# Kernel tuning notes

Measured on AMD Instinct MI355X. Metric: run time of the kernel, lower is better.

The kernel has to match this reference:

```python
"""Two layers of a hybrid decoder trunk with parallel head groups (Hymba-style).

Each layer is one conditioned mixer sub-layer with sandwich RMSNorm:
  (shift, scale, gate) = silu(c) @ W_ada + b_ada                       c: (BATCH, D_MODEL)
  h = RMSNorm_pre(x) * (1 + scale) + shift                             x: (BATCH, SEQ, D_MODEL)
  [x_rnn | g_rnn | x_pool | g_pool] = h @ W_in                         single combined input projection
  y_rnn  = RG-LRU(causal depthwise conv4(x_rnn)) * silu(g_rnn)         8 heads x 128
  y_pool = LayerScale(blockdiag(trailing multi-scale mean(x_pool) - x_pool)) * silu(g_pool)
                                                                       4 groups x 256, windows 2/4/8/16
  y = concat(y_rnn, y_pool) @ W_out                                    single output projection
  x = x + gate * RMSNorm_post(y)
All mixing is causal. Output: (BATCH, SEQ, D_MODEL).
"""
import jax
import jax.numpy as jnp
from jax import lax

D_MODEL = 1024
BATCH = 8
SEQ = 4096
DEPTH = 2

D_RNN = D_MODEL
D_POOL = D_MODEL
D_MIX = D_RNN + D_POOL
N_RNN_HEADS = 8
RNN_HEAD_DIM = D_RNN // N_RNN_HEADS
CONV_WIDTH = 4
LRU_C = 8.0
POOL_WINDOWS = (2, 4, 8, 16)
N_POOL_GROUPS = len(POOL_WINDOWS)
POOL_GROUP_DIM = D_POOL // N_POOL_GROUPS
NORM_EPS = 1e-6


def rmsnorm(x, g):
    xf = x.astype(jnp.float32)
    y = xf * lax.rsqrt(jnp.mean(xf * xf, axis=-1, keepdims=True) + NORM_EPS)
    return (y * g.astype(jnp.float32)).astype(x.dtype)


def causal_depthwise_conv(x, w, b):
    y = lax.conv_general_dilated(
        x, w[:, None, :].astype(x.dtype), window_strides=(1,),
        padding=[(CONV_WIDTH - 1, 0)],
        dimension_numbers=("NWC", "WIO", "NWC"),
        feature_group_count=x.shape[-1])
    return y + b


def rg_lru(x, w_a, b_a, w_x, b_x, lam):
    B, S, _ = x.shape
    xh = x.reshape(B, S, N_RNN_HEADS, RNN_HEAD_DIM)
    r = jax.nn.sigmoid(jnp.einsum("bshi,hij->bshj", xh, w_a) + b_a).reshape(B, S, D_RNN)
    i = jax.nn.sigmoid(jnp.einsum("bshi,hij->bshj", xh, w_x) + b_x).reshape(B, S, D_RNN)
    log_a = -LRU_C * r.astype(jnp.float32) * jax.nn.softplus(-lam.astype(jnp.float32))
    a = jnp.exp(log_a)
    mult = jnp.sqrt(-jnp.expm1(2.0 * log_a))
    u = mult * (i * x).astype(jnp.float32)

    def step(h, inp):
        a_t, u_t = inp
        h = a_t * h + u_t
        return h, h

    h0 = jnp.zeros((B, D_RNN), jnp.float32)
    _, hs = lax.scan(step, h0, (jnp.swapaxes(a, 0, 1), jnp.swapaxes(u, 0, 1)))
    return jnp.swapaxes(hs, 0, 1).astype(x.dtype)


def multi_scale_pool(x, w, b, scale):
    B, S, _ = x.shape
    xg = x.reshape(B, S, N_POOL_GROUPS, POOL_GROUP_DIM).astype(jnp.float32)
    cs = jnp.cumsum(xg, axis=1)
    t = jnp.arange(S)
    means = []
    for g, win in enumerate(POOL_WINDOWS):
        csg = cs[:, :, g]
        lagged = jnp.pad(csg, ((0, 0), (win, 0), (0, 0)))[:, :S]
        count = jnp.minimum(t + 1, win).astype(jnp.float32)[None, :, None]
        means.append((csg - lagged) / count)
    pooled = (jnp.stack(means, axis=2) - xg).astype(x.dtype)
    y = jnp.einsum("bsgi,gij->bsgj", pooled, w) + b
    return y.reshape(B, S, D_POOL) * scale


def setup_inputs(seed: int = 0) -> dict:
    key = jax.random.key(seed)
    ks = jax.random.split(key, 24)
    f32 = jnp.float32
    nrm = lambda k, shape, s: jax.random.normal(k, shape, f32) * s
    L = DEPTH
    x = jax.random.normal(ks[0], (BATCH, SEQ, D_MODEL), f32)
    c = jax.random.normal(ks[1], (BATCH, D_MODEL), f32)
    ada_w = nrm(ks[2], (L, D_MODEL, 3 * D_MODEL), 0.5 * D_MODEL ** -0.5)
    ada_b = nrm(ks[3], (L, 3 * D_MODEL), 0.01)
    pre_norm_g = 1.0 + nrm(ks[4], (L, D_MODEL), 0.05)
    w_in = nrm(ks[5], (L, D_MODEL, 2 * D_MIX), D_MODEL ** -0.5)
    conv_w = nrm(ks[6], (L, CONV_WIDTH, D_RNN), CONV_WIDTH ** -0.5)
    conv_b = nrm(ks[7], (L, D_RNN), 0.01)
    gate_a_w = nrm(ks[8], (L, N_RNN_HEADS, RNN_HEAD_DIM, RNN_HEAD_DIM), RNN_HEAD_DIM ** -0.5)
    gate_a_b = nrm(ks[9], (L, N_RNN_HEADS, RNN_HEAD_DIM), 0.01)
    gate_x_w = nrm(ks[10], (L, N_RNN_HEADS, RNN_HEAD_DIM, RNN_HEAD_DIM), RNN_HEAD_DIM ** -0.5)
    gate_x_b = nrm(ks[11], (L, N_RNN_HEADS, RNN_HEAD_DIM), 0.01)
    a_c = jax.random.uniform(ks[12], (L, D_RNN), f32, 0.9, 0.999)
    a0 = a_c ** (1.0 / LRU_C)
    lru_lambda = jnp.log(a0) - jnp.log1p(-a0)
    pool_w = nrm(ks[13], (L, N_POOL_GROUPS, POOL_GROUP_DIM, POOL_GROUP_DIM), POOL_GROUP_DIM ** -0.5)
    pool_b = nrm(ks[14], (L, N_POOL_GROUPS, POOL_GROUP_DIM), 0.01)
    pool_scale = jax.random.uniform(ks[15], (L, D_POOL), f32, 0.5, 1.5)
    w_out = nrm(ks[16], (L, D_MIX, D_MODEL), D_MIX ** -0.5)
    post_norm_g = 1.0 + nrm(ks[17], (L, D_MODEL), 0.05)
    return {"x": x, "c": c, "ada_w": ada_w, "ada_b": ada_b, "pre_norm_g": pre_norm_g,
            "w_in": w_in, "conv_w": conv_w, "conv_b": conv_b,
            "gate_a_w": gate_a_w, "gate_a_b": gate_a_b, "gate_x_w": gate_x_w, "gate_x_b": gate_x_b,
            "lru_lambda": lru_lambda, "pool_w": pool_w, "pool_b": pool_b, "pool_scale": pool_scale,
            "w_out": w_out, "post_norm_g": post_norm_g}


def reference(x, c, ada_w, ada_b, pre_norm_g, w_in, conv_w, conv_b,
              gate_a_w, gate_a_b, gate_x_w, gate_x_b, lru_lambda,
              pool_w, pool_b, pool_scale, w_out, post_norm_g):
    c_act = jax.nn.silu(c)
    for l in range(DEPTH):
        mod = c_act @ ada_w[l] + ada_b[l]
        shift, scale, gate = jnp.split(mod, 3, axis=-1)
        h = rmsnorm(x, pre_norm_g[l]) * (1.0 + scale[:, None, :]) + shift[:, None, :]
        proj = h @ w_in[l]
        x_rnn, g_rnn, x_pool, g_pool = jnp.split(
            proj, [D_RNN, 2 * D_RNN, 2 * D_RNN + D_POOL], axis=-1)
        u = causal_depthwise_conv(x_rnn, conv_w[l], conv_b[l])
        y_rnn = rg_lru(u, gate_a_w[l], gate_a_b[l], gate_x_w[l], gate_x_b[l],
                       lru_lambda[l]) * jax.nn.silu(g_rnn)
        y_pool = multi_scale_pool(x_pool, pool_w[l], pool_b[l], pool_scale[l]) * jax.nn.silu(g_pool)
        y = jnp.concatenate([y_rnn, y_pool], axis=-1) @ w_out[l]
        x = x + gate[:, None, :] * rmsnorm(y, post_norm_g[l])
    return x
```

## Files before the change

kernel.hip:

```cpp
#include <hip/hip_runtime.h>
#include <hip/hip_cooperative_groups.h>
#include <cstdio>
#include <cstdint>
namespace cg = cooperative_groups;
__device__ __forceinline__ int opaque_tid() { int t = threadIdx.x; asm volatile("" : "+v"(t)); return t; }
namespace pg8 {
#define PG8_LAS __attribute__((address_space(3)))
typedef unsigned short bf16_t;
typedef short bf16x8 __attribute__((ext_vector_type(8)));
typedef float f32x4 __attribute__((ext_vector_type(4)));
typedef unsigned u32x4 __attribute__((ext_vector_type(4)));
constexpr int BM = 256, BK = 64, HALF = 128, HTB = HALF * BK * 2  , STAGE_BYTES = 8 * HTB, NXCD = 8, WGM = 8;

__host__ __device__ __forceinline__ int lds_byte(int r, int c) { const int st = (r >> 4) * 2 + (c >> 5), rr = r & 15, cc = c & 31, ob = rr * 64 + cc * 2; return st * 1024 + (ob ^ (((ob >> 9) & 1) << 5)); }
__host__ __device__ __forceinline__ void stage_rc(int b, int& R, int& C) { const int st = b / 1024, sb = b % 1024, swz = sb ^ (((sb >> 9) & 1) << 5); R = (st >> 1) * 16 + swz / 64; C = (st & 1) * 32 + (swz % 64) / 2; }
__host__ __device__ __forceinline__ int perm32(int rho) { const int n = rho >> 4, i = rho & 15; return 8 * (i >> 2) + 4 * n + (i & 3); }

struct Unit { int pm, pn; };
struct Gemm { const bf16_t* A; const bf16_t* Bt; int M, N, K; };

struct StaticOrder {
    int nM, nN, nwg, G, c;
    __host__ __device__ void init(int M, int N, int G_, int c_) { nM = M / BM; nN = N / BM; nwg = nM * nN; G = G_; c = c_; }
    __host__ __device__ bool next(int i, Unit& u) const {
        const long L = (long)i * G + c; if (L >= nwg) return false;
        int wgid = (int)L; { const int q = nwg / NXCD, r = nwg % NXCD, xcd = wgid % NXCD, off = wgid / NXCD; wgid = (xcd < r ? xcd * (q + 1) : r * (q + 1) + (xcd - r) * q) + off; }
        const int nig = WGM * nN, gid = wgid / nig, fm = gid * WGM, gsz = (nM - fm) < WGM ? (nM - fm) : WGM;
        u.pm = fm + ((wgid % nig) % gsz); u.pn = (wgid % nig) / gsz; return true;
    }
    __device__ __forceinline__ void a_ready(const Unit&) const {}
    __device__ __forceinline__ void done(const Unit&) const {}
};

__device__ __forceinline__ unsigned cvt_pk_bf16(float lo, float hi) { unsigned r; asm volatile("v_cvt_pk_bf16_f32 %0, %1, %2" : "=v"(r) : "v"(lo), "v"(hi)); return r; }
typedef float f32x2 __attribute__((ext_vector_type(2)));
__device__ __forceinline__ f32x2 gelu_pk(f32x2 v) {
    const f32x2 av = __builtin_elementwise_abs(v), d = av * 0.2316418882f + 1.0f;
    f32x2 t; t.x = __builtin_amdgcn_rcpf(d.x); t.y = __builtin_amdgcn_rcpf(d.y);
    f32x2 q = t * 0.5307027145f + (-0.7265760135f); q = q * t + 0.7107068705f; q = q * t + (-0.142248368f); q = q * t + 0.127414796f; q = q * t;
    const f32x2 s = (v * v) * (-0.72134752044f);
    f32x2 e; e.x = __builtin_amdgcn_exp2f(s.x); e.y = __builtin_amdgcn_exp2f(s.y);
    const f32x2 m = v * (q * e), r = v - m;
    f32x2 o; o.x = v.x < 0.f ? m.x : r.x; o.y = v.y < 0.f ? m.y : r.y; return o;
}

template <int ACT  > struct EpiBf16 {
    static constexpr bool PERM = true, AFTER_DRAIN = false; static_assert(ACT == 0 || ACT == 1, "EpiBf16: ACT is 0 (none) or 1 (gelu_pk)");
    bf16_t* O; int ldc; const float* bias; int split_cols; size_t split_stride; float scale0;
    __device__ __forceinline__ void operator()(const f32x4 (&acc)[2][2][4][2], const Unit& u, int wr, int wc, int fr, int fq) const {
        const int row0 = u.pm * BM + wr * 64 + fr; int colt = u.pn * BM; bf16_t* base = O;
        float sc = 1.f; if (split_cols) { const int t = colt / split_cols; base += (size_t)t * split_stride; colt -= t * split_cols; if (t == 0) sc = scale0; }
        const int col0 = colt + wc * 32 + 8 * fq, bcol0 = u.pn * BM + wc * 32 + 8 * fq;
        f32x4 bv[2][2];
#pragma unroll
        for (int bj = 0; bj < 2; ++bj)
#pragma unroll
            for (int n = 0; n < 2; ++n) bv[bj][n] = bias ? *(const f32x4*)(bias + bcol0 + bj * HALF + 4 * n) : (f32x4){0.f, 0.f, 0.f, 0.f};
#pragma unroll
        for (int ai = 0; ai < 2; ++ai)
#pragma unroll
            for (int m = 0; m < 4; ++m) { bf16_t* rowp = base + (size_t)(row0 + ai * HALF + m * 16) * ldc + col0;
#pragma unroll
                for (int bj = 0; bj < 2; ++bj) { f32x4 v0 = acc[ai][bj][m][0] + bv[bj][0], v1 = acc[ai][bj][m][1] + bv[bj][1];
                    if (ACT == 1) { f32x2 a = gelu_pk((f32x2){v0[0], v0[1]}), b = gelu_pk((f32x2){v0[2], v0[3]}), c = gelu_pk((f32x2){v1[0], v1[1]}), d = gelu_pk((f32x2){v1[2], v1[3]});
                        v0 = (f32x4){a.x, a.y, b.x, b.y}; v1 = (f32x4){c.x, c.y, d.x, d.y}; }
                    v0 = v0 * sc; v1 = v1 * sc; u32x4 w; w.x = cvt_pk_bf16(v0[0], v0[1]); w.y = cvt_pk_bf16(v0[2], v0[3]); w.z = cvt_pk_bf16(v1[0], v1[1]); w.w = cvt_pk_bf16(v1[2], v1[3]);
                    *(u32x4*)(rowp + bj * HALF) = w; } }
    }
};
template <class Epi, class Sched, bool ALIGN_EPI = false, bool SP2 = false>
__device__ __forceinline__ void gemm_phase(PG8_LAS unsigned char* lds, const Gemm g, const Sched& S, const Epi& E) {
    const int tid = opaque_tid(), wid = __builtin_amdgcn_readfirstlane(tid >> 6), lane = tid & 63, wr = wid >> 2, wc = wid & 3, fr = lane & 15, fq = lane >> 4;
    const int K = g.K, nt = K / BK;
    unsigned voffA[2], voffB[2];
#pragma unroll
    for (int i = 0; i < 2; ++i) { int R, C; stage_rc(tid * 16 + i * 8192, R, C); const int Rb = Epi::PERM ? ((R & ~31) + perm32(R & 31)) : R;
        voffA[i] = (unsigned)(R * K + C) * 2u; voffB[i] = (unsigned)(Rb * K + C) * 2u; }
    const size_t kstep = (size_t)(BK * 2);
    const size_t hstep = (size_t)HALF * K * 2;
    const size_t tstep = 2 * hstep;
    const unsigned ldsw = (unsigned)wid * 1024u;
    const int aoff = lds_byte(wr * 64 + fr, fq * 8), boff = lds_byte(wc * 32 + fr, fq * 8);
#define PG8_SA(b, h) (((b) * 2 + (h)) * HTB)
#define PG8_SB(b, h) ((4 + (b) * 2 + (h)) * HTB)
#define PG8_STAGE(bufoff, gbase, voff) do { _Pragma("unroll") for (int _i = 0; _i < 2; ++_i) \
        __builtin_amdgcn_global_load_lds((const unsigned*)((const char*)(gbase) + (voff)[_i]), (PG8_LAS unsigned*)(lds + (bufoff) + ldsw + _i * 8192), 16, 0, 0); } while (0)
#define PG8_LDA(dst, b, h) do { _Pragma("unroll") for (int m = 0; m < 4; ++m) _Pragma("unroll") for (int k = 0; k < 2; ++k) dst[m][k] = *(const PG8_LAS bf16x8*)(lds + PG8_SA(b, h) + aoff + m * 2048 + k * 1024); } while (0)
#define PG8_LDB(dst, b, h) do { _Pragma("unroll") for (int n = 0; n < 2; ++n) _Pragma("unroll") for (int k = 0; k < 2; ++k) dst[n][k] = *(const PG8_LAS bf16x8*)(lds + PG8_SB(b, h) + boff + n * 2048 + k * 1024); } while (0)
#define PG8_MMA(ai, bj, At, Bt) do { __builtin_amdgcn_s_setprio(1); _Pragma("unroll") for (int m = 0; m < 4; ++m) _Pragma("unroll") for (int n = 0; n < 2; ++n) _Pragma("unroll") for (int k = 0; k < 2; ++k) \
        acc[ai][bj][m][n] = __builtin_amdgcn_mfma_f32_16x16x32_bf16(Bt[n][k], At[m][k], acc[ai][bj][m][n], 0, 0, 0); __builtin_amdgcn_s_setprio(0); } while (0)
#define PG8_WAIT_V(n) asm volatile("s_waitcnt vmcnt(" #n ")" ::: "memory")
#define PG8_WAIT_L(n) asm volatile("s_waitcnt lgkmcnt(" #n ")" ::: "memory")
#define PG8_BAR __builtin_amdgcn_s_barrier()
#define PG8_SCHED __builtin_amdgcn_sched_barrier(0)
    Unit cur, nxt; int ui = 0;
    if (!S.next(0, cur)) return;
    f32x4 acc[2][2][4][2];
#pragma unroll
    for (int a = 0; a < 2; ++a)
#pragma unroll
        for (int b = 0; b < 2; ++b)
#pragma unroll
            for (int m = 0; m < 4; ++m)
#pragma unroll
                for (int n = 0; n < 2; ++n) acc[a][b][m][n] = (f32x4){0.f, 0.f, 0.f, 0.f};
    bf16x8 At[4][2], B0[2][2], B1[2][2];
    const char* cA = (const char*)g.A + (size_t)cur.pm * tstep; const char* cB = (const char*)g.Bt + (size_t)cur.pn * tstep;
    S.a_ready(cur);
    if constexpr (SP2) {
        PG8_STAGE(PG8_SB(0, 0), cB, voffB); PG8_STAGE(PG8_SB(0, 1), cB + hstep, voffB); PG8_STAGE(PG8_SA(0, 0), cA, voffA); PG8_STAGE(PG8_SA(0, 1), cA + hstep, voffA);
        if (wr == 1) PG8_BAR;
        PG8_WAIT_V(2); PG8_BAR;
        PG8_STAGE(PG8_SB(1, 0), cB + kstep, voffB); PG8_STAGE(PG8_SA(1, 0), cA + kstep, voffA); PG8_STAGE(PG8_SB(1, 1), cB + hstep + kstep, voffB);
        PG8_WAIT_V(6); PG8_BAR;
    } else {
        PG8_STAGE(PG8_SB(0, 0), cB, voffB); PG8_STAGE(PG8_SA(0, 0), cA, voffA); PG8_STAGE(PG8_SB(0, 1), cB + hstep, voffB); PG8_STAGE(PG8_SA(0, 1), cA + hstep, voffA);
        if (wr == 1) PG8_BAR;
        PG8_WAIT_V(4); PG8_BAR;
        PG8_STAGE(PG8_SB(1, 0), cB + kstep, voffB); PG8_STAGE(PG8_SA(1, 0), cA + kstep, voffA); PG8_STAGE(PG8_SB(1, 1), cB + hstep + kstep, voffB);
        PG8_WAIT_V(6); PG8_BAR;
    }
    for (;;) {
        const bool has_next = S.next(ui + 1, nxt);
        const char* nA = has_next ? (const char*)g.A + (size_t)nxt.pm * tstep : cA; const char* nB = has_next ? (const char*)g.Bt + (size_t)nxt.pn * tstep : cB;
        for (int t = 0; t < nt; t += 2) {
            const bool last = (t == nt - 2);
            const char* a1 = cA + (size_t)(t + 1) * kstep;
            const char* a2 = last ? nA : cA + (size_t)(t + 2) * kstep; const char* b2 = last ? nB : cB + (size_t)(t + 2) * kstep;
            const char* a3 = a2 + kstep; const char* b3 = b2 + kstep;
            if (last && has_next) S.a_ready(nxt);
            if constexpr (SP2) {
            PG8_LDB(B0, 0, 0); PG8_LDB(B1, 0, 1); PG8_SCHED; PG8_LDA(At, 0, 0); PG8_STAGE(PG8_SA(1, 1), a1 + hstep, voffA);
            PG8_WAIT_V(8); PG8_WAIT_L(0); PG8_BAR; PG8_MMA(0, 0, At, B0); PG8_MMA(0, 1, At, B1); PG8_BAR; PG8_SCHED;
            PG8_LDA(At, 0, 1); PG8_STAGE(PG8_SB(0, 0), b2, voffB); PG8_STAGE(PG8_SB(0, 1), b2 + hstep, voffB); PG8_STAGE(PG8_SA(0, 0), a2, voffA);
            PG8_WAIT_V(8); PG8_WAIT_L(0); PG8_BAR; PG8_MMA(1, 0, At, B0); PG8_MMA(1, 1, At, B1); PG8_BAR; PG8_SCHED;
            PG8_LDB(B0, 1, 0); PG8_LDB(B1, 1, 1); PG8_SCHED; PG8_LDA(At, 1, 0); PG8_STAGE(PG8_SA(0, 1), a2 + hstep, voffA);
            PG8_WAIT_V(8); PG8_WAIT_L(0); PG8_BAR; PG8_MMA(0, 0, At, B0); PG8_MMA(0, 1, At, B1); PG8_BAR; PG8_SCHED;
            PG8_LDA(At, 1, 1); PG8_STAGE(PG8_SB(1, 0), b3, voffB); PG8_STAGE(PG8_SB(1, 1), b3 + hstep, voffB); PG8_STAGE(PG8_SA(1, 0), a3, voffA);
            PG8_WAIT_V(8); PG8_WAIT_L(0); PG8_BAR; PG8_MMA(1, 0, At, B0); PG8_MMA(1, 1, At, B1); PG8_BAR; PG8_SCHED;
            } else {
            PG8_LDB(B0, 0, 0); PG8_SCHED; PG8_LDA(At, 0, 0); PG8_STAGE(PG8_SA(1, 1), a1 + hstep, voffA);
            PG8_WAIT_L(8); PG8_BAR; PG8_WAIT_L(0); PG8_MMA(0, 0, At, B0); PG8_BAR; PG8_SCHED;
            PG8_LDB(B1, 0, 1); PG8_STAGE(PG8_SB(0, 0), b2, voffB);
            PG8_BAR; PG8_WAIT_L(0); PG8_MMA(0, 1, At, B1); PG8_BAR;
            PG8_LDA(At, 0, 1); PG8_STAGE(PG8_SA(0, 0), a2, voffA);
            PG8_BAR; PG8_WAIT_L(0); PG8_MMA(1, 0, At, B0); PG8_BAR; PG8_SCHED;
            PG8_STAGE(PG8_SB(0, 1), b2 + hstep, voffB);
            PG8_WAIT_V(6); PG8_BAR; PG8_MMA(1, 1, At, B1); PG8_BAR;
            PG8_LDB(B0, 1, 0); PG8_SCHED; PG8_LDA(At, 1, 0); PG8_STAGE(PG8_SA(0, 1), a2 + hstep, voffA);
            PG8_WAIT_L(8); PG8_BAR; PG8_WAIT_L(0); PG8_MMA(0, 0, At, B0); PG8_BAR; PG8_SCHED;
            PG8_LDB(B1, 1, 1); PG8_STAGE(PG8_SB(1, 0), b3, voffB);
            PG8_BAR; PG8_WAIT_L(0); PG8_MMA(0, 1, At, B1); PG8_BAR;
            PG8_LDA(At, 1, 1); PG8_STAGE(PG8_SA(1, 0), a3, voffA);
            PG8_BAR; PG8_WAIT_L(0); PG8_MMA(1, 0, At, B0); PG8_BAR; PG8_SCHED;
            PG8_STAGE(PG8_SB(1, 1), b3 + hstep, voffB);
            PG8_WAIT_V(6); PG8_BAR; PG8_MMA(1, 1, At, B1); PG8_BAR;
            }
        }
        if constexpr (ALIGN_EPI) { if (wr == 0) PG8_BAR; }
        if constexpr (!Epi::AFTER_DRAIN) { E(acc, cur, wr, wc, fr, fq); S.done(cur); }
        if (!has_next) break;
#pragma unroll
        for (int a = 0; a < 2; ++a)
#pragma unroll
            for (int b = 0; b < 2; ++b)
#pragma unroll
                for (int m = 0; m < 4; ++m)
#pragma unroll
                    for (int n = 0; n < 2; ++n) acc[a][b][m][n] = (f32x4){0.f, 0.f, 0.f, 0.f};
        cur = nxt; cA = nA; cB = nB; ++ui;
        if constexpr (ALIGN_EPI) { if (wr == 1) PG8_BAR; }
    }
    PG8_WAIT_V(0);
    if constexpr (!ALIGN_EPI) { if (wr == 0) PG8_BAR; }
    PG8_BAR;
    if constexpr (Epi::AFTER_DRAIN) { E.fused(acc, cur, wr, wc, fr, fq, lds, wid, lane); S.done(cur); }
#undef PG8_SA
#undef PG8_SB
#undef PG8_STAGE
#undef PG8_LDA
#undef PG8_LDB
#undef PG8_MMA
#undef PG8_WAIT_V
#undef PG8_WAIT_L
#undef PG8_BAR
#undef PG8_SCHED
}
}
#ifndef PG8_SP2
#define PG8_SP2 true
#endif
#ifndef PG8_ALIGN
#define PG8_ALIGN true
#endif
#ifndef MK_N_LAUNCHES
#define MK_N_LAUNCHES 1
#endif

constexpr int NB = 8, SEQ = 4096, D = 1024, T = NB * SEQ, NPROJ = 4096, DMIX = 2048;
constexpr int NPH = 10;
constexpr float EPS = 1e-6f;
constexpr size_t MiB = 1u << 20;
constexpr size_t WS_WIN = 0, WS_WOUT = 16 * MiB, WS_GW = 24 * MiB, WS_PW = 25 * MiB, WS_MOD = 26 * MiB;
constexpr size_t WS_H = 32 * MiB, WS_YCAT = 96 * MiB, WS_PROJ = 224 * MiB, WS_Y = WS_PROJ, WS_END = 480 * MiB;
constexpr size_t WS_CTL = 28 * MiB, CTL_BYTES = 16384;
constexpr int LDS_BYTES = 147456, LDS_BST_OFF = 131072 + 64;

#define LAS __attribute__((address_space(3)))
typedef unsigned short bf16;
typedef float f32x4 __attribute__((ext_vector_type(4)));
typedef float f32x2 __attribute__((ext_vector_type(2)));
typedef unsigned u32x4 __attribute__((ext_vector_type(4)));
typedef unsigned u32x2 __attribute__((ext_vector_type(2)));
typedef short bf16x8 __attribute__((ext_vector_type(8)));

struct Args { const float* in[18]; float* out; unsigned char* ws; int ph_lo, ph_hi; };

__device__ __forceinline__ unsigned pk2(float lo, float hi) { return pg8::cvt_pk_bf16(lo, hi); }
__device__ __forceinline__ float bflo(unsigned w) { return __uint_as_float(w << 16); }
__device__ __forceinline__ float bfhi(unsigned w) { return __uint_as_float(w & 0xffff0000u); }
__device__ __forceinline__ float wave_sum(float v) {
#pragma unroll
    for (int o = 1; o < 64; o <<= 1) v += __shfl_xor(v, o);
    return v;
}
__device__ __forceinline__ float sigmoidf_(float x) { return 1.0f / (1.0f + __expf(-x)); }
__device__ __forceinline__ float siluf_(float x) { return x / (1.0f + __expf(-x)); }

__device__ __forceinline__ void transpose_item(const float* W, int K, int N, bf16* WT, LAS float* scr, int item, int lane) {
    const int nblk = N / 32, kb = item / nblk, nb = item % nblk, k0 = 64 * kb, n0 = 32 * nb;
#pragma unroll 8
    for (int i = 0; i < 32; ++i) { const int kk = 2 * i + (lane >> 5); scr[kk * 33 + (lane & 31)] = W[(size_t)(k0 + kk) * N + n0 + (lane & 31)]; }
    asm volatile("s_waitcnt lgkmcnt(0)" ::: "memory");
    const int c = lane & 7;
#pragma unroll
    for (int j = 0; j < 4; ++j) { const int n = (lane >> 3) + 8 * j; const LAS float* s = scr + (8 * c) * 33 + n;
        u32x4 o; o.x = pk2(s[0 * 33], s[1 * 33]); o.y = pk2(s[2 * 33], s[3 * 33]); o.z = pk2(s[4 * 33], s[5 * 33]); o.w = pk2(s[6 * 33], s[7 * 33]);
        *(u32x4*)(WT + (size_t)(n0 + n) * K + k0 + 8 * c) = o; }
    asm volatile("s_waitcnt lgkmcnt(0)" ::: "memory");
}

__device__ __forceinline__ void phase_prep(const Args& a, LAS unsigned char* lds) {
    const int tid = opaque_tid(), lane = tid & 63, wv = tid >> 6;
    const int G = gridDim.x;
    unsigned char* ws = a.ws;
    {
        LAS float* sc = (LAS float*)lds;
        LAS float* red = (LAS float*)(lds + 32768);
        const float* c = a.in[1]; const float* ada_w = a.in[2]; const float* ada_b = a.in[3];
        float* MOD = (float*)(ws + WS_MOD);
        if ((int)blockIdx.x < 192) {
            for (int i = tid; i < 8192; i += 512) sc[i] = siluf_(c[i]);
            __syncthreads();
            for (int unit = blockIdx.x; unit < 192; unit += G) {
                const int l = unit / 96, cb = (unit % 96) * 32, cl = tid & 31, ks = tid >> 5;
                const float* wp = ada_w + (size_t)l * 1024 * 3072 + (size_t)(ks * 64) * 3072 + cb + cl;
                float acc[8];
#pragma unroll
                for (int b = 0; b < 8; ++b) acc[b] = 0.f;
#pragma unroll 4
                for (int k = 0; k < 64; ++k) { const float w = wp[(size_t)k * 3072];
#pragma unroll
                    for (int b = 0; b < 8; ++b) acc[b] += sc[b * 1024 + ks * 64 + k] * w; }
#pragma unroll
                for (int b = 0; b < 8; ++b) red[(ks * 8 + b) * 32 + cl] = acc[b];
                __syncthreads();
                if (tid < 256) { const int b = tid >> 5; float s = 0.f;
#pragma unroll
                    for (int k2 = 0; k2 < 16; ++k2) s += red[(k2 * 8 + b) * 32 + cl];
                    MOD[(l * 8 + b) * 3072 + cb + cl] = s + ada_b[l * 3072 + cb + cl]; }
                __syncthreads();
            }
        }
        __syncthreads();
    }
    {
        LAS float* scr = (LAS float*)(lds + wv * 16384);
        const int gw = blockIdx.x * 8 + wv, NGW = G * 8;
        constexpr int I_IN = (1024 / 64) * (4096 / 32), I_OUT = (2048 / 64) * (1024 / 32);
        for (int it = gw; it < 2 * (I_IN + I_OUT); it += NGW) {
            int r = it;
            if (r < 2 * I_IN) { const int l = r / I_IN; r -= l * I_IN;
                transpose_item(a.in[5] + (size_t)l * 1024 * 4096, 1024, 4096, (bf16*)(ws + WS_WIN) + (size_t)l * 4096 * 1024, scr, r, lane); }
            else { r -= 2 * I_IN; const int l = r / I_OUT; r -= l * I_OUT;
                transpose_item(a.in[16] + (size_t)l * 2048 * 1024, 2048, 1024, (bf16*)(ws + WS_WOUT) + (size_t)l * 1024 * 2048, scr, r, lane); }
        }
    }
    {
        const size_t gt = (size_t)blockIdx.x * 512 + tid, GT = (size_t)G * 512;
        bf16* GWp = (bf16*)(ws + WS_GW); bf16* PWp = (bf16*)(ws + WS_PW);
        const float* ga = a.in[8]; const float* gx = a.in[10]; const float* pw = a.in[13];
        for (size_t i = gt; i < (size_t)2 * 8 * 4 * 64 * 128; i += GT) {
            const int k = (int)(i & 127), n = (int)((i >> 7) & 63), q = (int)((i >> 13) & 3), lh = (int)(i >> 15);
            const float v = (n < 32) ? ga[((size_t)lh * 128 + k) * 128 + q * 32 + n] : gx[((size_t)lh * 128 + k) * 128 + q * 32 + n - 32];
            GWp[i] = (bf16)(pk2(v, 0.f) & 0xffffu);
        }
        for (size_t i = gt; i < (size_t)2 * 4 * 256 * 256; i += GT) {
            const int k = (int)(i & 255), n = (int)((i >> 8) & 255), lg = (int)(i >> 16);
            const float v = pw[((size_t)lg * 256 + k) * 256 + n];
            PWp[i] = (bf16)(pk2(v, 0.f) & 0xffffu);
        }
    }
}

constexpr int RPW = 4;
__device__ __forceinline__ void phase_h0(const Args& a) {
    const int tid = opaque_tid(), lane = tid & 63, wv = tid >> 6;
    const int gw = blockIdx.x * 8 + wv, NGW = gridDim.x * 8;
    const float* x = a.in[0]; const float* g = a.in[4]; const float* MOD = (const float*)(a.ws + WS_MOD);
    bf16* H = (bf16*)(a.ws + WS_H);
    for (int m0 = gw * RPW; m0 < T; m0 += NGW * RPW) {
        f32x4 v[RPW][4];
#pragma unroll
        for (int r = 0; r < RPW; ++r) { const f32x4* xr = (const f32x4*)(x + (size_t)(m0 + r) * D) + lane;
#pragma unroll
            for (int j = 0; j < 4; ++j) v[r][j] = __builtin_nontemporal_load(xr + 64 * j); }
        const int b = m0 >> 12;
        const float* sh = MOD + (size_t)b * 3072; const float* scl = sh + 1024;
#pragma unroll
        for (int r = 0; r < RPW; ++r) {
            float ss = 0.f;
#pragma unroll
            for (int j = 0; j < 4; ++j) ss += (v[r][j].x * v[r][j].x + v[r][j].y * v[r][j].y) + (v[r][j].z * v[r][j].z + v[r][j].w * v[r][j].w);
            const float rstd = 1.0f / sqrtf(wave_sum(ss) * (1.0f / D) + EPS);
            u32x2* o = (u32x2*)(H + (size_t)(m0 + r) * D) + lane;
#pragma unroll
            for (int j = 0; j < 4; ++j) { const int col = 4 * lane + 256 * j;
                const f32x4 gg = *(const f32x4*)(g + col), s4 = *(const f32x4*)(scl + col), h4 = *(const f32x4*)(sh + col);
                const f32x4 rr = v[r][j] * rstd * gg * (s4 + 1.0f) + h4;
                u32x2 w; w.x = pk2(rr.x, rr.y); w.y = pk2(rr.z, rr.w); o[64 * j] = w; }
        }
    }
}

__device__ __forceinline__ void phase_post(const Args& a, int l) {
    const int tid = opaque_tid(), lane = tid & 63, wv = tid >> 6;
    const int gw = blockIdx.x * 8 + wv, NGW = gridDim.x * 8;
    const float* xin = (l == 0) ? a.in[0] : a.out; float* out = a.out;
    const bf16* Y = (const bf16*)(a.ws + WS_Y); bf16* H = (bf16*)(a.ws + WS_H);
    const float* MOD = (const float*)(a.ws + WS_MOD);
    const float* gpost = a.in[17] + l * D; const float* gpre = a.in[4] + (l + 1) * D;
    for (int m0 = gw * RPW; m0 < T; m0 += NGW * RPW) {
        f32x4 xv[RPW][4]; u32x2 yw[RPW][4];
#pragma unroll
        for (int r = 0; r < RPW; ++r) { const f32x4* xr = (const f32x4*)(xin + (size_t)(m0 + r) * D) + lane; const u32x2* yr = (const u32x2*)(Y + (size_t)(m0 + r) * D) + lane;
#pragma unroll
            for (int j = 0; j < 4; ++j) { xv[r][j] = xr[64 * j]; yw[r][j] = yr[64 * j]; } }
        const int b = m0 >> 12;
        const float* gate = MOD + (size_t)(l * 8 + b) * 3072 + 2048;
        const float* sh = MOD + (size_t)(8 + b) * 3072; const float* scl = sh + 1024;
#pragma unroll
        for (int r = 0; r < RPW; ++r) {
            f32x4 yv[4]; float ss = 0.f;
#pragma unroll
            for (int j = 0; j < 4; ++j) { const u32x2 w = yw[r][j]; yv[j] = (f32x4){bflo(w.x), bfhi(w.x), bflo(w.y), bfhi(w.y)};
                ss += (yv[j].x * yv[j].x + yv[j].y * yv[j].y) + (yv[j].z * yv[j].z + yv[j].w * yv[j].w); }
            const float rstd = 1.0f / sqrtf(wave_sum(ss) * (1.0f / D) + EPS);
            float ss2 = 0.f;
#pragma unroll
            for (int j = 0; j < 4; ++j) { const int col = 4 * lane + 256 * j;
                const f32x4 gp = *(const f32x4*)(gpost + col), gt = *(const f32x4*)(gate + col);
                const f32x4 xn = xv[r][j] + gt * (yv[j] * rstd * gp);
                xv[r][j] = xn;
                if (l == 0) *((f32x4*)(out + (size_t)(m0 + r) * D + col)) = xn;
                else __builtin_nontemporal_store(xn, (f32x4*)(out + (size_t)(m0 + r) * D + col));
                ss2 += (xn.x * xn.x + xn.y * xn.y) + (xn.z * xn.z + xn.w * xn.w); }
            if (l == 0) {
                const float rstd2 = 1.0f / sqrtf(wave_sum(ss2) * (1.0f / D) + EPS);
                u32x2* o = (u32x2*)(H + (size_t)(m0 + r) * D) + lane;
#pragma unroll
                for (int j = 0; j < 4; ++j) { const int col = 4 * lane + 256 * j;
                    const f32x4 gg = *(const f32x4*)(gpre + col), s4 = *(const f32x4*)(scl + col), h4 = *(const f32x4*)(sh + col);
                    const f32x4 rr = xv[r][j] * rstd2 * gg * (s4 + 1.0f) + h4;
                    u32x2 w; w.x = pk2(rr.x, rr.y); w.y = pk2(rr.z, rr.w); o[64 * j] = w; }
            }
        }
    }
}
#define XB_TMO      128
#define XB_XCNT(j)  (256  + 64 * (j))
#define XB_XSUB(j)  (1280 + 64 * (j))
#define XB_XGEN(j)  (2304 + 64 * (j))
#define XB_TOP      3328
#define XB_TOPGEN   3392
#define XCD_BAR_WORDS 3456
#define XB_SPIN_CAP (1u << 18)

__device__ __forceinline__ unsigned xb_ld(unsigned* p)              { return __hip_atomic_load(p, __ATOMIC_RELAXED, __HIP_MEMORY_SCOPE_AGENT); }
__device__ __forceinline__ unsigned xb_add(unsigned* p, unsigned v) { return __hip_atomic_fetch_add(p, v, __ATOMIC_RELAXED, __HIP_MEMORY_SCOPE_AGENT); }
__device__ __forceinline__ unsigned xb_xcc_id() { return (unsigned)__builtin_amdgcn_s_getreg((3 << 11) | 20) & 0xFu; }
#define XB_SPIN(cond, bar) do { unsigned _sp = 0; while (cond) { __builtin_amdgcn_s_sleep(1); \
    if ((++_sp & 255u) == 0u) { if (xb_ld(&(bar)[XB_TMO])) break; if (_sp > XB_SPIN_CAP) { atomicAdd(&(bar)[XB_TMO], 1u); break; } } } } while (0)

struct XcdBarrier {
    unsigned* bar; unsigned x;
    volatile LAS unsigned* st;
};

__device__ __forceinline__ XcdBarrier xcd_barrier_post(unsigned* bar, volatile LAS unsigned* st) {
    XcdBarrier b; b.bar = bar; b.x = xb_xcc_id(); b.st = st;
    if (threadIdx.x == 0) (void)xb_add(&bar[XB_XCNT(b.x)], 1u);
    return b;
}
__device__ __forceinline__ void xcd_barrier_complete(unsigned* bar, unsigned x, unsigned& nloc, unsigned& nx) {
    const unsigned G = gridDim.x * gridDim.y * gridDim.z;
    unsigned sum, cnt, mine, sp = 0u;
    for (;;) {
        sum = 0u; cnt = 0u; mine = 0u;
#pragma unroll
        for (unsigned j = 0; j < 16; ++j) { const unsigned c = xb_ld(&bar[XB_XCNT(j)]); sum += c; cnt += (c > 0u) ? 1u : 0u; mine = (j == x) ? c : mine; }
        if (sum == G) break;
        __builtin_amdgcn_s_sleep(1);
        if ((++sp & 255u) == 0u) { if (xb_ld(&bar[XB_TMO])) break; if (sp > XB_SPIN_CAP) { atomicAdd(&bar[XB_TMO], 1u); break; } }
    }
    nloc = mine > 0u ? mine : 1u; nx = cnt > 0u ? cnt : 1u;
}

__device__ __forceinline__ void xcd_barrier(const XcdBarrier& b) {
    asm volatile("s_waitcnt vmcnt(0)" ::: "memory");
    __syncthreads();
    if (threadIdx.x == 0) {
        unsigned* bar = b.bar;
        __builtin_amdgcn_s_waitcnt(0);
        unsigned nloc = b.st[0], nx = b.st[1];
        if (nloc == 0u) { xcd_barrier_complete(bar, b.x, nloc, nx); b.st[0] = nloc; b.st[1] = nx; }
        const unsigned old = xb_add(&bar[XB_XSUB(b.x)], 1u);
        const unsigned gen = old / nloc;
        if (old + 1u == (gen + 1u) * nloc) {
            __builtin_amdgcn_fence(__ATOMIC_RELEASE, "agent");
            asm volatile("s_waitcnt vmcnt(0)" ::: "memory");
            const unsigned og = xb_add(&bar[XB_TOP], 1u);
            const unsigned tg = og / nx;
            if (og + 1u == (tg + 1u) * nx) xb_add(&bar[XB_TOPGEN], 1u);
            else XB_SPIN(xb_ld(&bar[XB_TOPGEN]) == tg, bar);
            __builtin_amdgcn_fence(__ATOMIC_ACQUIRE, "agent");
            xb_add(&bar[XB_XGEN(b.x)], 1u);
            asm volatile("s_waitcnt vmcnt(0)" ::: "memory");
        } else {
            XB_SPIN(xb_ld(&bar[XB_XGEN(b.x)]) == gen, bar);
            __builtin_amdgcn_fence(__ATOMIC_ACQUIRE, "agent");
            asm volatile("s_waitcnt vmcnt(0)" ::: "memory");
        }
    }
    __syncthreads();
}

#define LDS_BARRIER() do { asm volatile("s_waitcnt lgkmcnt(0)" ::: "memory"); __builtin_amdgcn_s_barrier(); asm volatile("" ::: "memory"); } while (0)
constexpr int XROW = 272;
constexpr int CROW = 132;
constexpr int R_XT = 0, R_UT = 35840, R_AT = 70656, R_VT = 87552, R_EP = 104448, R_CWT = 105472, R_WG = 108032;
__device__ __forceinline__ float fast_sigmoid(float x) { return __builtin_amdgcn_rcpf(1.0f + __builtin_amdgcn_exp2f(-1.4426950408889634f * x)); }
__device__ __forceinline__ void rnn_unit(const Args& a, int l, int u, LAS unsigned char* lds) {
    const int tid = opaque_tid(), lane = tid & 63, wv = tid >> 6, fr = lane & 15, fq = lane >> 4;
    const int xcd = u & 7, jj = u >> 3, q = jj & 3, bh = (jj >> 2) * 8 + xcd, b = bh >> 3, h = bh & 7;
    const bf16* PROJ = (const bf16*)(a.ws + WS_PROJ); bf16* YCAT = (bf16*)(a.ws + WS_YCAT);
    const bf16* xr_base = PROJ + (size_t)(b * SEQ) * NPROJ + h * 128;
    const bf16* gr_base = PROJ + (size_t)(b * SEQ) * NPROJ + 1024 + h * 128 + q * 32;
    bf16* y_base = YCAT + (size_t)(b * SEQ) * DMIX + h * 128 + q * 32;
    LAS unsigned char* XT = lds + R_XT; LAS unsigned char* UT = lds + R_UT;
    LAS float* AT = (LAS float*)(lds + R_AT); LAS float* VT = (LAS float*)(lds + R_VT);
    LAS float* EP = (LAS float*)(lds + R_EP);
    LAS unsigned char* WG = lds + R_WG;
    {
        const bf16* gw = (const bf16*)(a.ws + WS_GW) + (size_t)((l * 8 + h) * 4 + q) * 64 * 128;
#pragma unroll
        for (int i = 0; i < 2; ++i) { const int id = tid + 512 * i, row = id >> 4, cc = id & 15; *(LAS u32x4*)(WG + row * XROW + cc * 16) = *(const u32x4*)(gw + row * 128 + cc * 8); }
    }
    const int ck = tid & 15, tg = tid >> 4;
    LAS float* CWT = (LAS float*)(lds + R_CWT);
    for (int i = tid; i < 640; i += 512) { const int r = i >> 7, c = i & 127;
        CWT[i] = (r < 4) ? a.in[6][(size_t)l * 4 * 1024 + r * 1024 + h * 128 + c] : a.in[7][(size_t)l * 1024 + h * 128 + c]; }
    if (tid < 96) {
        const int r = tid >> 5, c = tid & 31, ch = h * 128 + q * 32 + c; float v;
        if (r == 0) v = a.in[9][l * 1024 + ch];
        else if (r == 1) v = a.in[11][l * 1024 + ch];
        else v = 8.0f * 1.4426950408889634f * log1pf(expf(-a.in[12][l * 1024 + ch]));
        EP[r * 32 + c] = v;
    }
    u32x4 pf[4], pfh = (u32x4){0u, 0u, 0u, 0u};
#pragma unroll
    for (int i = 0; i < 4; ++i) { const int id = tid + 512 * i, row = id >> 4, cc = id & 15; pf[i] = *(const u32x4*)(xr_base + (size_t)row * NPROJ + cc * 8); }
    const int sc_ci = lane >> 4, sc_sg = lane & 15, sc_c = wv * 4 + sc_ci;
    float hcar = 0.f;
#pragma unroll
    for (int i = 0; i < 4; ++i) { const int id = tid + 512 * i, row = id >> 4, cc = id & 15; *(LAS u32x4*)(XT + (3 + row) * XROW + cc * 16) = pf[i]; }
    if (tid < 48) *(LAS u32x4*)(XT + (tid >> 4) * XROW + (tid & 15) * 16) = pfh;
    for (int tile = 0; tile < SEQ / 128; ++tile) {
        const int t0 = tile * 128;
        LDS_BARRIER();
        {
            const int t0n = (tile + 1 < SEQ / 128) ? t0 + 128 : t0;
#pragma unroll
            for (int i = 0; i < 4; ++i) { const int id = tid + 512 * i, row = id >> 4, cc = id & 15; pf[i] = *(const u32x4*)(xr_base + (size_t)(t0n + row) * NPROJ + cc * 8); }
            if (tid < 48) pfh = *(const u32x4*)(xr_base + (size_t)(t0n - 3 + (tid >> 4)) * NPROJ + (tid & 15) * 8);
        }
        unsigned short gpre[8];
#pragma unroll
        for (int j = 0; j < 8; ++j) gpre[j] = gr_base[(size_t)(t0 + sc_sg * 8 + j) * NPROJ + sc_c];
        {
            f32x2 o[4][4], cw[4][4];
            {
                const f32x4 b0 = *(const LAS f32x4*)(CWT + 4 * 128 + ck * 8), b1 = *(const LAS f32x4*)(CWT + 4 * 128 + ck * 8 + 4);
#pragma unroll
                for (int i = 0; i < 4; ++i) { o[i][0] = (f32x2){b0.x, b0.y}; o[i][1] = (f32x2){b0.z, b0.w}; o[i][2] = (f32x2){b1.x, b1.y}; o[i][3] = (f32x2){b1.z, b1.w}; }
            }
#pragma unroll
            for (int k = 0; k < 4; ++k) { const f32x4 w0 = *(const LAS f32x4*)(CWT + k * 128 + ck * 8), w1 = *(const LAS f32x4*)(CWT + k * 128 + ck * 8 + 4);
                cw[k][0] = (f32x2){w0.x, w0.y}; cw[k][1] = (f32x2){w0.z, w0.w}; cw[k][2] = (f32x2){w1.x, w1.y}; cw[k][3] = (f32x2){w1.z, w1.w}; }
#pragma unroll
            for (int r = 0; r < 7; ++r) {
                const u32x4 w = *(const LAS u32x4*)(XT + (tg * 4 + r) * XROW + ck * 16);
                const f32x2 xv[4] = {(f32x2){bflo(w.x), bfhi(w.x)}, (f32x2){bflo(w.y), bfhi(w.y)}, (f32x2){bflo(w.z), bfhi(w.z)}, (f32x2){bflo(w.w), bfhi(w.w)}};
#pragma unroll
                for (int i = 0; i < 4; ++i) { const int k = r - i; if (k >= 0 && k < 4) {
#pragma unroll
                    for (int e = 0; e < 4; ++e) o[i][e] = __builtin_elementwise_fma(cw[k][e], xv[e], o[i][e]); } }
            }
#pragma unroll
            for (int i = 0; i < 4; ++i) { u32x4 w; w.x = pk2(o[i][0].x, o[i][0].y); w.y = pk2(o[i][1].x, o[i][1].y); w.z = pk2(o[i][2].x, o[i][2].y); w.w = pk2(o[i][3].x, o[i][3].y);
                *(LAS u32x4*)(UT + (tg * 4 + i) * XROW + ck * 16) = w; }
        }
        LDS_BARRIER();
        {
            f32x4 acc[4];
#pragma unroll
            for (int nb = 0; nb < 4; ++nb) acc[nb] = (f32x4){0.f, 0.f, 0.f, 0.f};
#pragma unroll
            for (int kb = 0; kb < 4; ++kb) { const bf16x8 uf = *(const LAS bf16x8*)(UT + (wv * 16 + fr) * XROW + kb * 64 + fq * 16);
#pragma unroll
                for (int nb = 0; nb < 4; ++nb) acc[nb] = __builtin_amdgcn_mfma_f32_16x16x32_bf16(*(const LAS bf16x8*)(WG + (nb * 16 + fr) * XROW + kb * 64 + fq * 16), uf, acc[nb], 0, 0, 0); }
            const int tk = wv * 16 + fr;
#pragma unroll
            for (int nb2 = 0; nb2 < 2; ++nb2) {
                const int c0 = nb2 * 16 + 4 * fq;
                const u32x2 uw = *(const LAS u32x2*)(UT + tk * XROW + (q * 32 + c0) * 2);
                const f32x4 uu = (f32x4){bflo(uw.x), bfhi(uw.x), bflo(uw.y), bfhi(uw.y)};
                const f32x4 ra = acc[nb2] + *(const LAS f32x4*)(EP + c0), rx = acc[nb2 + 2] + *(const LAS f32x4*)(EP + 32 + c0), sp8 = *(const LAS f32x4*)(EP + 64 + c0);
#pragma unroll
                for (int e = 0; e < 4; ++e) { const float r = fast_sigmoid(ra[e]), ig = fast_sigmoid(rx[e]);
                    const float av = __builtin_amdgcn_exp2f(-r * sp8[e]);
                    const float m2 = fmaxf(__builtin_fmaf(-av, av, 1.0f), 0.f);
                    AT[(c0 + e) * CROW + tk] = av; VT[(c0 + e) * CROW + tk] = __builtin_amdgcn_sqrtf(m2) * (ig * uu[e]); }
            }
        }
        LDS_BARRIER();
        {
            const f32x4 a0 = *(const LAS f32x4*)(AT + sc_c * CROW + sc_sg * 8), a1 = *(const LAS f32x4*)(AT + sc_c * CROW + sc_sg * 8 + 4);
            const f32x4 v0 = *(const LAS f32x4*)(VT + sc_c * CROW + sc_sg * 8), v1 = *(const LAS f32x4*)(VT + sc_c * CROW + sc_sg * 8 + 4);
            const float av[8] = {a0.x, a0.y, a0.z, a0.w, a1.x, a1.y, a1.z, a1.w}, vv[8] = {v0.x, v0.y, v0.z, v0.w, v1.x, v1.y, v1.z, v1.w};
            float hl[8], pp[8]; float hcur = 0.f, pcur = 1.f;
#pragma unroll
            for (int j = 0; j < 8; ++j) { hcur = __builtin_fmaf(av[j], hcur, vv[j]); pcur *= av[j]; hl[j] = hcur; pp[j] = pcur; }
            float P = pcur, H = hcur;
#pragma unroll
            for (int d = 1; d < 16; d <<= 1) { const float Pp = __shfl_up(P, d, 16), Hp = __shfl_up(H, d, 16); if (sc_sg >= d) { H = __builtin_fmaf(P, Hp, H); P *= Pp; } }
            float Pe = __shfl_up(P, 1, 16), He = __shfl_up(H, 1, 16); if (sc_sg == 0) { Pe = 1.f; He = 0.f; }
            const float carry = __builtin_fmaf(Pe, hcar, He);
            const float hend = __builtin_fmaf(P, hcar, H);
            hcar = __shfl(hend, 15, 16);
#pragma unroll
            for (int j = 0; j < 8; ++j) { const float hv = __builtin_fmaf(pp[j], carry, hl[j]); unsigned gw_ = gpre[j]; asm volatile("" : "+v"(gw_)); const float gv = __uint_as_float(gw_ << 16);
                const float yv = hv * gv * fast_sigmoid(gv);
                y_base[(size_t)(t0 + sc_sg * 8 + j) * DMIX + sc_c] = (bf16)(pk2(yv, 0.f) & 0xffffu); }
        }
#pragma unroll
        for (int i = 0; i < 4; ++i) { const int id = tid + 512 * i, row = id >> 4, cc = id & 15; *(LAS u32x4*)(XT + (3 + row) * XROW + cc * 16) = pf[i]; }
        if (tid < 48) *(LAS u32x4*)(XT + (tid >> 4) * XROW + (tid & 15) * 16) = pfh;
    }
    LDS_BARRIER();
}

constexpr int PROW = 528;
constexpr int R_XP = 0, R_PT = 42240;
__device__ __forceinline__ void pool_units(const Args& a, int l, int u, LAS unsigned char* lds) {
    const int tid = opaque_tid(), lane = tid & 63, wv = tid >> 6, fr = lane & 15, fq = lane >> 4;
    const int g = u & 3, bi = u >> 2, win = 2 << g;
    const bf16* PROJ = (const bf16*)(a.ws + WS_PROJ); bf16* YCAT = (bf16*)(a.ws + WS_YCAT);
    LAS unsigned char* XP = lds + R_XP; LAS unsigned char* PT = lds + R_PT;
    const bf16* pw = (const bf16*)(a.ws + WS_PW) + (size_t)(l * 4 + g) * 256 * 256;
    bf16x8 Wf[2][8];
#pragma unroll
    for (int nb = 0; nb < 2; ++nb)
#pragma unroll
        for (int kb = 0; kb < 8; ++kb) Wf[nb][kb] = *(const bf16x8*)(pw + (size_t)(wv * 32 + nb * 16 + fr) * 256 + kb * 32 + fq * 8);
    f32x4 pb[2], ps[2];
#pragma unroll
    for (int nb = 0; nb < 2; ++nb) { const int n = wv * 32 + nb * 16 + 4 * fq;
        pb[nb] = *(const f32x4*)(a.in[14] + (size_t)l * 1024 + g * 256 + n); ps[nb] = *(const f32x4*)(a.in[15] + (size_t)l * 1024 + g * 256 + n); }
    const int ck = tid & 31, tg = tid >> 5;
    u32x4 pf[5];
    {
        const int tile = bi * 8, b = tile >> 6, t0 = (tile & 63) * 64;
        const bf16* xp_base = PROJ + (size_t)(b * SEQ) * NPROJ + 2048 + g * 256;
#pragma unroll
        for (int i = 0; i < 5; ++i) { const int id = tid + 512 * i, row = id >> 5, cc = id & 31, t = t0 - 16 + row;
            const u32x4 v = *(const u32x4*)(xp_base + (size_t)(t < 0 ? 0 : t) * NPROJ + cc * 8); pf[i] = (t < 0) ? (u32x4){0u, 0u, 0u, 0u} : v; }
    }
#pragma unroll
    for (int i = 0; i < 5; ++i) { const int id = tid + 512 * i, row = id >> 5, cc = id & 31; *(LAS u32x4*)(XP + row * PROW + cc * 16) = pf[i]; }
    for (int it = 0; it < 8; ++it) {
        const int tile = bi * 8 + it, b = tile >> 6, t0 = (tile & 63) * 64;
        const bf16* gp_base = PROJ + (size_t)(b * SEQ) * NPROJ + 3072 + g * 256;
        bf16* y_base = YCAT + (size_t)(b * SEQ) * DMIX + 1024 + g * 256;
        LDS_BARRIER();
        {
            const int tile2 = bi * 8 + ((it + 1 < 8) ? it + 1 : it), b2 = tile2 >> 6, t02 = (tile2 & 63) * 64;
            const bf16* xp_base = PROJ + (size_t)(b2 * SEQ) * NPROJ + 2048 + g * 256;
#pragma unroll
            for (int i = 0; i < 5; ++i) { const int id = tid + 512 * i, row = id >> 5, cc = id & 31, t = t02 - 16 + row;
                const u32x4 v = *(const u32x4*)(xp_base + (size_t)(t < 0 ? 0 : t) * NPROJ + cc * 8); pf[i] = (t < 0) ? (u32x4){0u, 0u, 0u, 0u} : v; }
        }
        u32x2 gp[4][2];
#pragma unroll
        for (int tb = 0; tb < 4; ++tb)
#pragma unroll
            for (int nb = 0; nb < 2; ++nb) gp[tb][nb] = *(const u32x2*)(gp_base + (size_t)(t0 + tb * 16 + fr) * NPROJ + wv * 32 + nb * 16 + 4 * fq);
        {
            float s[8];
#pragma unroll
            for (int e = 0; e < 8; ++e) s[e] = 0.f;
            const int r0 = tg * 4 + 16;
            for (int r = r0 - win + 1; r < r0; ++r) { const u32x4 w = *(const LAS u32x4*)(XP + r * PROW + ck * 16);
                s[0] += bflo(w.x); s[1] += bfhi(w.x); s[2] += bflo(w.y); s[3] += bfhi(w.y); s[4] += bflo(w.z); s[5] += bfhi(w.z); s[6] += bflo(w.w); s[7] += bfhi(w.w); }
#pragma unroll
            for (int i = 0; i < 4; ++i) {
                const u32x4 w = *(const LAS u32x4*)(XP + (r0 + i) * PROW + ck * 16);
                const float xv[8] = {bflo(w.x), bfhi(w.x), bflo(w.y), bfhi(w.y), bflo(w.z), bfhi(w.z), bflo(w.w), bfhi(w.w)};
                const int t = t0 + tg * 4 + i; const float inv = __builtin_amdgcn_rcpf((float)((t + 1 < win) ? (t + 1) : win));
                float p[8];
#pragma unroll
                for (int e = 0; e < 8; ++e) { s[e] += xv[e]; p[e] = __builtin_fmaf(s[e], inv, -xv[e]); }
                u32x4 o; o.x = pk2(p[0], p[1]); o.y = pk2(p[2], p[3]); o.z = pk2(p[4], p[5]); o.w = pk2(p[6], p[7]);
                *(LAS u32x4*)(PT + (tg * 4 + i) * PROW + ck * 16) = o;
                const u32x4 wo = *(const LAS u32x4*)(XP + (r0 + i - win + 1) * PROW + ck * 16);
                s[0] -= bflo(wo.x); s[1] -= bfhi(wo.x); s[2] -= bflo(wo.y); s[3] -= bfhi(wo.y); s[4] -= bflo(wo.z); s[5] -= bfhi(wo.z); s[6] -= bflo(wo.w); s[7] -= bfhi(wo.w);
            }
        }
        LDS_BARRIER();
#pragma unroll
        for (int tb = 0; tb < 4; ++tb) {
            f32x4 acc[2] = {(f32x4){0.f, 0.f, 0.f, 0.f}, (f32x4){0.f, 0.f, 0.f, 0.f}};
#pragma unroll
            for (int kb = 0; kb < 8; ++kb) { const bf16x8 pfm = *(const LAS bf16x8*)(PT + (tb * 16 + fr) * PROW + kb * 64 + fq * 16);
#pragma unroll
                for (int nb = 0; nb < 2; ++nb) acc[nb] = __builtin_amdgcn_mfma_f32_16x16x32_bf16(Wf[nb][kb], pfm, acc[nb], 0, 0, 0); }
            const int t = t0 + tb * 16 + fr;
#pragma unroll
            for (int nb = 0; nb < 2; ++nb) { const int n = wv * 32 + nb * 16 + 4 * fq;
                const u32x2 gw2 = gp[tb][nb];
                const f32x4 gv = (f32x4){bflo(gw2.x), bfhi(gw2.x), bflo(gw2.y), bfhi(gw2.y)};
                f32x4 r = (acc[nb] + pb[nb]) * ps[nb];
#pragma unroll
                for (int e = 0; e < 4; ++e) r[e] *= gv[e] * fast_sigmoid(gv[e]);
                u32x2 o; o.x = pk2(r.x, r.y); o.y = pk2(r.z, r.w);
                *(u32x2*)(y_base + (size_t)t * DMIX + n) = o; }
        }
#pragma unroll
        for (int i = 0; i < 5; ++i) { const int id = tid + 512 * i, row = id >> 5, cc = id & 31; *(LAS u32x4*)(XP + row * PROW + cc * 16) = pf[i]; }
    }
    LDS_BARRIER();
}

__device__ __forceinline__ void phase_mixer(const Args& a, int l, LAS unsigned char* lds) {
#ifndef MK_MIX
#define MK_MIX 3
#endif
#ifndef MK_DBL_RNN
#define MK_DBL_RNN 0
#endif
#ifndef MK_DBL_POOL
#define MK_DBL_POOL 0
#endif
    for (int rep = 0; rep < 1 + ((l == 0) ? MK_DBL_RNN : 0); ++rep) for (int u = blockIdx.x; u < 256; u += gridDim.x) rnn_unit(a, l, u, lds);
    for (int rep = 0; rep < 1 + ((l == 0) ? MK_DBL_POOL : 0); ++rep) for (int u = blockIdx.x; u < 256; u += gridDim.x) pool_units(a, l, u, lds);
}
#ifndef MK_DBL_PH
#define MK_DBL_PH -1
#endif
#ifndef MK_MASK
#define MK_MASK 63
#endif
__global__ void __launch_bounds__(512, 2) mk_fwd(Args a) {
    extern __shared__ __attribute__((aligned(16))) unsigned char lds_raw[];
    LAS unsigned char* lds = (LAS unsigned char*)lds_raw;
    cg::grid_group grid = cg::this_grid();
    volatile LAS unsigned* bst = (volatile LAS unsigned*)(lds + LDS_BST_OFF);
    if (threadIdx.x < 4) bst[threadIdx.x] = 0u;
    __syncthreads();
    XcdBarrier xbar = xcd_barrier_post((unsigned*)(a.ws + WS_CTL), bst);
#define GRID_BAR() do { if (a.ph_hi - a.ph_lo > 64) grid.sync(); else xcd_barrier(xbar); } while (0)
    for (int ph = a.ph_lo; ph < a.ph_hi; ++ph) {
#if MK_DBL_PH >= 0
      for (int rep = 0; rep < ((ph == MK_DBL_PH) ? 2 : 1); ++rep) {
        if (rep) GRID_BAR();
#endif
        if (ph == 0) { if (MK_MASK & 1) phase_prep(a, lds); }
        else if (ph == 1) { if (MK_MASK & 2) phase_h0(a); }
        else {
            const int l = (ph - 2) >> 2, sub = (ph - 2) & 3;
            if (sub == 0) { if (MK_MASK & 4) {
                pg8::Gemm g{(const pg8::bf16_t*)(a.ws + WS_H), (const pg8::bf16_t*)(a.ws + WS_WIN) + (size_t)l * NPROJ * D, T, NPROJ, D};
                pg8::StaticOrder S; S.init(T, NPROJ, gridDim.x, (int)blockIdx.x);
                pg8::EpiBf16<0> E{(pg8::bf16_t*)(a.ws + WS_PROJ), NPROJ, nullptr, 0, 0, 1.f};
                pg8::gemm_phase<pg8::EpiBf16<0>, pg8::StaticOrder, PG8_ALIGN, PG8_SP2>(lds, g, S, E); }
            } else if (sub == 1) {
                if (MK_MASK & 8) phase_mixer(a, l, lds);
            } else if (sub == 2) { if (MK_MASK & 16) {
                pg8::Gemm g{(const pg8::bf16_t*)(a.ws + WS_YCAT), (const pg8::bf16_t*)(a.ws + WS_WOUT) + (size_t)l * D * DMIX, T, D, DMIX};
                pg8::StaticOrder S; S.init(T, D, gridDim.x, (int)blockIdx.x);
                pg8::EpiBf16<0> E{(pg8::bf16_t*)(a.ws + WS_Y), D, nullptr, 0, 0, 1.f};
                pg8::gemm_phase<pg8::EpiBf16<0>, pg8::StaticOrder, PG8_ALIGN, PG8_SP2>(lds, g, S, E); }
            } else {
                if (MK_MASK & 32) phase_post(a, l);
            }
        }
#if MK_DBL_PH >= 0
      }
#endif
        if (ph + 1 < a.ph_hi) GRID_BAR();
    }
}

extern "C" void kernel_launch(void* const* d_in, const int* in_sizes, int n_in, void* d_out, int out_size, void* d_ws, size_t ws_size, hipStream_t stream) {
    static int grid = 0;
    if (grid == 0) {
        if (n_in != 18 || in_sizes[0] != T * D || out_size != T * D || ws_size < WS_END) {
            fprintf(stderr, "kernel_launch: unexpected shapes (n_in %d, in0 %d, out %d, ws %zu); nothing launched\n", n_in, n_in > 0 ? in_sizes[0] : -1, out_size, ws_size); grid = -1; return; }
        int dev = 0, cus = 0, per_cu = 0;
        if (hipGetDevice(&dev) != hipSuccess || hipDeviceGetAttribute(&cus, hipDeviceAttributeMultiprocessorCount, dev) != hipSuccess) { grid = -1; return; }
        if (hipFuncSetAttribute((const void*)mk_fwd, hipFuncAttributeMaxDynamicSharedMemorySize, LDS_BYTES) != hipSuccess) { fprintf(stderr, "kernel_launch: hipFuncSetAttribute failed\n"); grid = -1; return; }
        if (hipOccupancyMaxActiveBlocksPerMultiprocessor(&per_cu, (const void*)mk_fwd, 512, LDS_BYTES) != hipSuccess || per_cu < 1) { fprintf(stderr, "kernel_launch: occupancy query says %d blocks per CU\n", per_cu); per_cu = 1; }
        (void)hipGetLastError();
        grid = cus;
    }
    if (grid < 0) return;
    Args a{};
    for (int i = 0; i < 18; ++i) a.in[i] = (const float*)d_in[i];
    a.out = (float*)d_out; a.ws = (unsigned char*)d_ws;
    if (hipMemsetAsync((char*)d_ws + WS_CTL, 0, CTL_BYTES, stream) != hipSuccess) { fprintf(stderr, "kernel_launch: memset of the barrier words failed\n"); return; }
#if MK_N_LAUNCHES == 1
    a.ph_lo = 0; a.ph_hi = NPH;
    void* args[] = {&a};
    const hipError_t e = hipLaunchCooperativeKernel((const void*)mk_fwd, dim3(grid), dim3(512), args, LDS_BYTES, stream);
    if (e != hipSuccess) fprintf(stderr, "kernel_launch: cooperative launch failed: %s (grid %d)\n", hipGetErrorString(e), grid);
#else
    for (int ph = 0; ph < NPH; ++ph) {
        a.ph_lo = ph; a.ph_hi = ph + 1;
        hipLaunchKernelGGL(mk_fwd, dim3(grid), dim3(512), LDS_BYTES, stream, a);
    }
#endif
}
```

Before: 1.438 ms.

## Prefetch gate tiles, use DPP scans, vectorize weight transposes, disable packed fp32

The RNN and pool mixers now load the next tile's gate values one iteration ahead into registers instead of loading them per tile. The 16-lane scan uses DPP row shifts and bpermute in place of shuffles, and the weight transposes in prep use vectorized tile loads. It also turns off packed-fp32 codegen, swaps in custom barrier and shuffle helpers, raises one unroll factor and replaces one LDS barrier with a waitcnt. The extra prefetch registers could reduce occupancy, and dropping that barrier may risk a race.

After: 1.423 ms. Within noise of the previous version (-1.1%).

```diff
diff --git a/kernel.hip b/kernel.hip
--- a/kernel.hip
+++ b/kernel.hip
@@ -4,6 +4,16 @@
 #include <cstdint>
 namespace cg = cooperative_groups;
 __device__ __forceinline__ int opaque_tid() { int t = threadIdx.x; asm volatile("" : "+v"(t)); return t; }
+#if defined(__HIP_DEVICE_COMPILE__)
+#pragma clang attribute push (__attribute__((target("no-packed-fp32-ops"))), apply_to = function)
+#endif
+__device__ __forceinline__ float u2f(unsigned x) { return __builtin_bit_cast(float, x); }
+__device__ __forceinline__ float i2f(int x) { return __builtin_bit_cast(float, x); }
+__device__ __forceinline__ int f2i(float x) { return __builtin_bit_cast(int, x); }
+__device__ __forceinline__ int lane_id_() { return (int)__builtin_amdgcn_mbcnt_hi(~0u, __builtin_amdgcn_mbcnt_lo(~0u, 0u)); }
+__device__ __forceinline__ float shfl_xor_(float v, int o) { return i2f(__builtin_amdgcn_ds_bpermute((lane_id_() ^ o) << 2, f2i(v))); }
+__device__ __forceinline__ float row_last_(float v) { return i2f(__builtin_amdgcn_ds_bpermute((lane_id_() | 15) << 2, f2i(v))); }
+__device__ __forceinline__ void sync_threads_() { __builtin_amdgcn_fence(__ATOMIC_RELEASE, "workgroup"); __builtin_amdgcn_s_barrier(); __builtin_amdgcn_fence(__ATOMIC_ACQUIRE, "workgroup"); }
 namespace pg8 {
 #define PG8_LAS __attribute__((address_space(3)))
 typedef unsigned short bf16_t;
@@ -202,7 +212,7 @@
 constexpr float EPS = 1e-6f;
 constexpr size_t MiB = 1u << 20;
 constexpr size_t WS_WIN = 0, WS_WOUT = 16 * MiB, WS_GW = 24 * MiB, WS_PW = 25 * MiB, WS_MOD = 26 * MiB;
-constexpr size_t WS_H = 32 * MiB, WS_YCAT = 96 * MiB, WS_PROJ = 224 * MiB, WS_Y = WS_PROJ, WS_END = 480 * MiB;
+constexpr size_t WS_H = 32 * MiB, WS_YCAT = 96 * MiB, WS_PROJ = 224 * MiB, WS_Y = WS_PROJ, WS_U = WS_H, WS_END = 480 * MiB;
 constexpr size_t WS_CTL = 28 * MiB, CTL_BYTES = 16384;
 constexpr int LDS_BYTES = 147456, LDS_BST_OFF = 131072 + 64;
 
@@ -217,27 +227,35 @@
 struct Args { const float* in[18]; float* out; unsigned char* ws; int ph_lo, ph_hi; };
 
 __device__ __forceinline__ unsigned pk2(float lo, float hi) { return pg8::cvt_pk_bf16(lo, hi); }
-__device__ __forceinline__ float bflo(unsigned w) { return __uint_as_float(w << 16); }
-__device__ __forceinline__ float bfhi(unsigned w) { return __uint_as_float(w & 0xffff0000u); }
+__device__ __forceinline__ float bflo(unsigned w) { return u2f(w << 16); }
+__device__ __forceinline__ float bfhi(unsigned w) { return u2f(w & 0xffff0000u); }
 __device__ __forceinline__ float wave_sum(float v) {
 #pragma unroll
-    for (int o = 1; o < 64; o <<= 1) v += __shfl_xor(v, o);
+    for (int o = 1; o < 64; o <<= 1) v += shfl_xor_(v, o);
     return v;
 }
 __device__ __forceinline__ float sigmoidf_(float x) { return 1.0f / (1.0f + __expf(-x)); }
 __device__ __forceinline__ float siluf_(float x) { return x / (1.0f + __expf(-x)); }
 
-__device__ __forceinline__ void transpose_item(const float* W, int K, int N, bf16* WT, LAS float* scr, int item, int lane) {
-    const int nblk = N / 32, kb = item / nblk, nb = item % nblk, k0 = 64 * kb, n0 = 32 * nb;
-#pragma unroll 8
-    for (int i = 0; i < 32; ++i) { const int kk = 2 * i + (lane >> 5); scr[kk * 33 + (lane & 31)] = W[(size_t)(k0 + kk) * N + n0 + (lane & 31)]; }
+__device__ __forceinline__ void transpose_tile(const float* W, int K, int N, bf16* WT, LAS float* scr, int k0, int n0, int drow, int lane) {
+    {
+        f32x4 v[8];
+#pragma unroll
+        for (int i = 0; i < 8; ++i) v[i] = *(const f32x4*)(W + (size_t)(k0 + (lane >> 3) + 8 * i) * N + n0 + (lane & 7) * 4);
+#pragma unroll
+        for (int i = 0; i < 8; ++i) { LAS float* d = scr + ((lane >> 3) + 8 * i) * 33 + (lane & 7) * 4; d[0] = v[i].x; d[1] = v[i].y; d[2] = v[i].z; d[3] = v[i].w; }
+    }
     asm volatile("s_waitcnt lgkmcnt(0)" ::: "memory");
     const int c = lane & 7;
 #pragma unroll
     for (int j = 0; j < 4; ++j) { const int n = (lane >> 3) + 8 * j; const LAS float* s = scr + (8 * c) * 33 + n;
         u32x4 o; o.x = pk2(s[0 * 33], s[1 * 33]); o.y = pk2(s[2 * 33], s[3 * 33]); o.z = pk2(s[4 * 33], s[5 * 33]); o.w = pk2(s[6 * 33], s[7 * 33]);
-        *(u32x4*)(WT + (size_t)(n0 + n) * K + k0 + 8 * c) = o; }
+        *(u32x4*)(WT + (size_t)(drow + n) * K + k0 + 8 * c) = o; }
     asm volatile("s_waitcnt lgkmcnt(0)" ::: "memory");
+}
+__device__ __forceinline__ void transpose_item(const float* W, int K, int N, bf16* WT, LAS float* scr, int item, int lane) {
+    const int nblk = N / 32, kb = item / nblk, nb = item % nblk;
+    transpose_tile(W, K, N, WT, scr, 64 * kb, 32 * nb, 32 * nb, lane);
 }
 
 __device__ __forceinline__ void phase_prep(const Args& a, LAS unsigned char* lds) {
@@ -251,28 +269,28 @@
         float* MOD = (float*)(ws + WS_MOD);
         if ((int)blockIdx.x < 192) {
             for (int i = tid; i < 8192; i += 512) sc[i] = siluf_(c[i]);
-            __syncthreads();
+            sync_threads_();
             for (int unit = blockIdx.x; unit < 192; unit += G) {
                 const int l = unit / 96, cb = (unit % 96) * 32, cl = tid & 31, ks = tid >> 5;
                 const float* wp = ada_w + (size_t)l * 1024 * 3072 + (size_t)(ks * 64) * 3072 + cb + cl;
                 float acc[8];
 #pragma unroll
                 for (int b = 0; b < 8; ++b) acc[b] = 0.f;
-#pragma unroll 4
+#pragma unroll 16
                 for (int k = 0; k < 64; ++k) { const float w = wp[(size_t)k * 3072];
 #pragma unroll
                     for (int b = 0; b < 8; ++b) acc[b] += sc[b * 1024 + ks * 64 + k] * w; }
 #pragma unroll
                 for (int b = 0; b < 8; ++b) red[(ks * 8 + b) * 32 + cl] = acc[b];
-                __syncthreads();
+                sync_threads_();
                 if (tid < 256) { const int b = tid >> 5; float s = 0.f;
 #pragma unroll
                     for (int k2 = 0; k2 < 16; ++k2) s += red[(k2 * 8 + b) * 32 + cl];
                     MOD[(l * 8 + b) * 3072 + cb + cl] = s + ada_b[l * 3072 + cb + cl]; }
-                __syncthreads();
+                sync_threads_();
             }
         }
-        __syncthreads();
+        sync_threads_();
     }
     {
         LAS float* scr = (LAS float*)(lds + wv * 16384);
@@ -287,18 +305,14 @@
         }
     }
     {
-        const size_t gt = (size_t)blockIdx.x * 512 + tid, GT = (size_t)G * 512;
+        LAS float* scr = (LAS float*)(lds + wv * 16384);
+        const int gw = blockIdx.x * 8 + wv, NGW = G * 8;
         bf16* GWp = (bf16*)(ws + WS_GW); bf16* PWp = (bf16*)(ws + WS_PW);
-        const float* ga = a.in[8]; const float* gx = a.in[10]; const float* pw = a.in[13];
-        for (size_t i = gt; i < (size_t)2 * 8 * 4 * 64 * 128; i += GT) {
-            const int k = (int)(i & 127), n = (int)((i >> 7) & 63), q = (int)((i >> 13) & 3), lh = (int)(i >> 15);
-            const float v = (n < 32) ? ga[((size_t)lh * 128 + k) * 128 + q * 32 + n] : gx[((size_t)lh * 128 + k) * 128 + q * 32 + n - 32];
-            GWp[i] = (bf16)(pk2(v, 0.f) & 0xffffu);
-        }
-        for (size_t i = gt; i < (size_t)2 * 4 * 256 * 256; i += GT) {
-            const int k = (int)(i & 255), n = (int)((i >> 8) & 255), lg = (int)(i >> 16);
-            const float v = pw[((size_t)lg * 256 + k) * 256 + n];
-            PWp[i] = (bf16)(pk2(v, 0.f) & 0xffffu);
+        for (int it = NGW - 1 - gw; it < 512; it += NGW) {
+            if (it < 256) { const int lh = it >> 4, r = it & 15, gate = r >> 3, kb = (r >> 2) & 1, q = r & 3;
+                transpose_tile((gate ? a.in[10] : a.in[8]) + (size_t)lh * 128 * 128, 128, 128, GWp + (size_t)lh * 4 * 64 * 128, scr, 64 * kb, 32 * q, q * 64 + gate * 32, lane); }
+            else { const int r = it - 256, lg = r >> 5, kb = (r >> 3) & 3, nb = r & 7;
+                transpose_tile(a.in[13] + (size_t)lg * 256 * 256, 256, 256, PWp + (size_t)lg * 256 * 256, scr, 64 * kb, 32 * nb, 32 * nb, lane); }
         }
     }
 }
@@ -322,7 +336,7 @@
             float ss = 0.f;
 #pragma unroll
             for (int j = 0; j < 4; ++j) ss += (v[r][j].x * v[r][j].x + v[r][j].y * v[r][j].y) + (v[r][j].z * v[r][j].z + v[r][j].w * v[r][j].w);
-            const float rstd = 1.0f / sqrtf(wave_sum(ss) * (1.0f / D) + EPS);
+            const float rstd = 1.0f / __builtin_sqrtf(wave_sum(ss) * (1.0f / D) + EPS);
             u32x2* o = (u32x2*)(H + (size_t)(m0 + r) * D) + lane;
 #pragma unroll
             for (int j = 0; j < 4; ++j) { const int col = 4 * lane + 256 * j;
@@ -355,7 +369,7 @@
 #pragma unroll
             for (int j = 0; j < 4; ++j) { const u32x2 w = yw[r][j]; yv[j] = (f32x4){bflo(w.x), bfhi(w.x), bflo(w.y), bfhi(w.y)};
                 ss += (yv[j].x * yv[j].x + yv[j].y * yv[j].y) + (yv[j].z * yv[j].z + yv[j].w * yv[j].w); }
-            const float rstd = 1.0f / sqrtf(wave_sum(ss) * (1.0f / D) + EPS);
+            const float rstd = 1.0f / __builtin_sqrtf(wave_sum(ss) * (1.0f / D) + EPS);
             float ss2 = 0.f;
 #pragma unroll
             for (int j = 0; j < 4; ++j) { const int col = 4 * lane + 256 * j;
@@ -366,7 +380,7 @@
                 else __builtin_nontemporal_store(xn, (f32x4*)(out + (size_t)(m0 + r) * D + col));
                 ss2 += (xn.x * xn.x + xn.y * xn.y) + (xn.z * xn.z + xn.w * xn.w); }
             if (l == 0) {
-                const float rstd2 = 1.0f / sqrtf(wave_sum(ss2) * (1.0f / D) + EPS);
+                const float rstd2 = 1.0f / __builtin_sqrtf(wave_sum(ss2) * (1.0f / D) + EPS);
                 u32x2* o = (u32x2*)(H + (size_t)(m0 + r) * D) + lane;
 #pragma unroll
                 for (int j = 0; j < 4; ++j) { const int col = 4 * lane + 256 * j;
@@ -390,7 +404,7 @@
 __device__ __forceinline__ unsigned xb_add(unsigned* p, unsigned v) { return __hip_atomic_fetch_add(p, v, __ATOMIC_RELAXED, __HIP_MEMORY_SCOPE_AGENT); }
 __device__ __forceinline__ unsigned xb_xcc_id() { return (unsigned)__builtin_amdgcn_s_getreg((3 << 11) | 20) & 0xFu; }
 #define XB_SPIN(cond, bar) do { unsigned _sp = 0; while (cond) { __builtin_amdgcn_s_sleep(1); \
-    if ((++_sp & 255u) == 0u) { if (xb_ld(&(bar)[XB_TMO])) break; if (_sp > XB_SPIN_CAP) { atomicAdd(&(bar)[XB_TMO], 1u); break; } } } } while (0)
+    if ((++_sp & 255u) == 0u) { if (xb_ld(&(bar)[XB_TMO])) break; if (_sp > XB_SPIN_CAP) { xb_add(&(bar)[XB_TMO], 1u); break; } } } } while (0)
 
 struct XcdBarrier {
     unsigned* bar; unsigned x;
@@ -411,14 +425,14 @@
         for (unsigned j = 0; j < 16; ++j) { const unsigned c = xb_ld(&bar[XB_XCNT(j)]); sum += c; cnt += (c > 0u) ? 1u : 0u; mine = (j == x) ? c : mine; }
         if (sum == G) break;
         __builtin_amdgcn_s_sleep(1);
-        if ((++sp & 255u) == 0u) { if (xb_ld(&bar[XB_TMO])) break; if (sp > XB_SPIN_CAP) { atomicAdd(&bar[XB_TMO], 1u); break; } }
+        if ((++sp & 255u) == 0u) { if (xb_ld(&bar[XB_TMO])) break; if (sp > XB_SPIN_CAP) { xb_add(&bar[XB_TMO], 1u); break; } }
     }
     nloc = mine > 0u ? mine : 1u; nx = cnt > 0u ? cnt : 1u;
 }
 
 __device__ __forceinline__ void xcd_barrier(const XcdBarrier& b) {
     asm volatile("s_waitcnt vmcnt(0)" ::: "memory");
-    __syncthreads();
+    sync_threads_();
     if (threadIdx.x == 0) {
         unsigned* bar = b.bar;
         __builtin_amdgcn_s_waitcnt(0);
@@ -442,13 +456,16 @@
             asm volatile("s_waitcnt vmcnt(0)" ::: "memory");
         }
     }
-    __syncthreads();
+    sync_threads_();
 }
 
 #define LDS_BARRIER() do { asm volatile("s_waitcnt lgkmcnt(0)" ::: "memory"); __builtin_amdgcn_s_barrier(); asm volatile("" ::: "memory"); } while (0)
 constexpr int XROW = 272;
 constexpr int CROW = 132;
 constexpr int R_XT = 0, R_UT = 35840, R_AT = 70656, R_VT = 87552, R_EP = 104448, R_CWT = 105472, R_WG = 108032;
+template <int D> __device__ __forceinline__ float dpp_row_shr(float old, float src) {
+    return i2f(__builtin_amdgcn_update_dpp(f2i(old), f2i(src), 0x110 | D, 0xf, 0xf, false)); }
+__device__ __forceinline__ float softplus_small_(float e) { return (e < 0.03f) ? e * (1.0f + e * (-0.5f + e * (0.33333334f + e * (-0.25f + e * 0.2f)))) : __builtin_logf(1.0f + e); }
 __device__ __forceinline__ float fast_sigmoid(float x) { return __builtin_amdgcn_rcpf(1.0f + __builtin_amdgcn_exp2f(-1.4426950408889634f * x)); }
 __device__ __forceinline__ void rnn_unit(const Args& a, int l, int u, LAS unsigned char* lds) {
     const int tid = opaque_tid(), lane = tid & 63, wv = tid >> 6, fr = lane & 15, fq = lane >> 4;
@@ -474,7 +491,7 @@
         const int r = tid >> 5, c = tid & 31, ch = h * 128 + q * 32 + c; float v;
         if (r == 0) v = a.in[9][l * 1024 + ch];
         else if (r == 1) v = a.in[11][l * 1024 + ch];
-        else v = 8.0f * 1.4426950408889634f * log1pf(expf(-a.in[12][l * 1024 + ch]));
+        else v = 8.0f * 1.4426950408889634f * softplus_small_(__builtin_expf(-a.in[12][l * 1024 + ch]));
         EP[r * 32 + c] = v;
     }
     u32x4 pf[4], pfh = (u32x4){0u, 0u, 0u, 0u};
@@ -482,6 +499,11 @@
     for (int i = 0; i < 4; ++i) { const int id = tid + 512 * i, row = id >> 4, cc = id & 15; pf[i] = *(const u32x4*)(xr_base + (size_t)row * NPROJ + cc * 8); }
     const int sc_ci = lane >> 4, sc_sg = lane & 15, sc_c = wv * 4 + sc_ci;
     float hcar = 0.f;
+    unsigned gcur[8], gnext[8];
+#pragma unroll
+    for (int j = 0; j < 8; ++j) gcur[j] = gr_base[(size_t)(sc_sg * 8 + j) * NPROJ + sc_c];
+#pragma unroll
+    for (int j = 0; j < 8; ++j) asm volatile("" : "+v"(gcur[j]));
 #pragma unroll
     for (int i = 0; i < 4; ++i) { const int id = tid + 512 * i, row = id >> 4, cc = id & 15; *(LAS u32x4*)(XT + (3 + row) * XROW + cc * 16) = pf[i]; }
     if (tid < 48) *(LAS u32x4*)(XT + (tid >> 4) * XROW + (tid & 15) * 16) = pfh;
@@ -494,9 +516,11 @@
             for (int i = 0; i < 4; ++i) { const int id = tid + 512 * i, row = id >> 4, cc = id & 15; pf[i] = *(const u32x4*)(xr_base + (size_t)(t0n + row) * NPROJ + cc * 8); }
             if (tid < 48) pfh = *(const u32x4*)(xr_base + (size_t)(t0n - 3 + (tid >> 4)) * NPROJ + (tid & 15) * 8);
         }
-        unsigned short gpre[8];
-#pragma unroll
-        for (int j = 0; j < 8; ++j) gpre[j] = gr_base[(size_t)(t0 + sc_sg * 8 + j) * NPROJ + sc_c];
+        {
+            const int t1 = (tile + 1 < SEQ / 128) ? t0 + 128 : t0;
+#pragma unroll
+            for (int j = 0; j < 8; ++j) gnext[j] = gr_base[(size_t)(t1 + sc_sg * 8 + j) * NPROJ + sc_c];
+        }
         {
             f32x2 o[4][4], cw[4][4];
             {
@@ -520,7 +544,7 @@
             for (int i = 0; i < 4; ++i) { u32x4 w; w.x = pk2(o[i][0].x, o[i][0].y); w.y = pk2(o[i][1].x, o[i][1].y); w.z = pk2(o[i][2].x, o[i][2].y); w.w = pk2(o[i][3].x, o[i][3].y);
                 *(LAS u32x4*)(UT + (tg * 4 + i) * XROW + ck * 16) = w; }
         }
-        LDS_BARRIER();
+        asm volatile("s_waitcnt lgkmcnt(0)" ::: "memory");
         {
             f32x4 acc[4];
 #pragma unroll
@@ -539,7 +563,7 @@
 #pragma unroll
                 for (int e = 0; e < 4; ++e) { const float r = fast_sigmoid(ra[e]), ig = fast_sigmoid(rx[e]);
                     const float av = __builtin_amdgcn_exp2f(-r * sp8[e]);
-                    const float m2 = fmaxf(__builtin_fmaf(-av, av, 1.0f), 0.f);
+                    const float m2 = __builtin_fmaxf(__builtin_fmaf(-av, av, 1.0f), 0.f);
                     AT[(c0 + e) * CROW + tk] = av; VT[(c0 + e) * CROW + tk] = __builtin_amdgcn_sqrtf(m2) * (ig * uu[e]); }
             }
         }
@@ -552,20 +576,24 @@
 #pragma unroll
             for (int j = 0; j < 8; ++j) { hcur = __builtin_fmaf(av[j], hcur, vv[j]); pcur *= av[j]; hl[j] = hcur; pp[j] = pcur; }
             float P = pcur, H = hcur;
-#pragma unroll
-            for (int d = 1; d < 16; d <<= 1) { const float Pp = __shfl_up(P, d, 16), Hp = __shfl_up(H, d, 16); if (sc_sg >= d) { H = __builtin_fmaf(P, Hp, H); P *= Pp; } }
-            float Pe = __shfl_up(P, 1, 16), He = __shfl_up(H, 1, 16); if (sc_sg == 0) { Pe = 1.f; He = 0.f; }
+            { float Pp = dpp_row_shr<1>(1.f, P), Hp = dpp_row_shr<1>(0.f, H); H = __builtin_fmaf(P, Hp, H); P *= Pp;
+              Pp = dpp_row_shr<2>(1.f, P); Hp = dpp_row_shr<2>(0.f, H); H = __builtin_fmaf(P, Hp, H); P *= Pp;
+              Pp = dpp_row_shr<4>(1.f, P); Hp = dpp_row_shr<4>(0.f, H); H = __builtin_fmaf(P, Hp, H); P *= Pp;
+              Pp = dpp_row_shr<8>(1.f, P); Hp = dpp_row_shr<8>(0.f, H); H = __builtin_fmaf(P, Hp, H); P *= Pp; }
+            const float Pe = dpp_row_shr<1>(1.f, P), He = dpp_row_shr<1>(0.f, H);
             const float carry = __builtin_fmaf(Pe, hcar, He);
             const float hend = __builtin_fmaf(P, hcar, H);
-            hcar = __shfl(hend, 15, 16);
-#pragma unroll
-            for (int j = 0; j < 8; ++j) { const float hv = __builtin_fmaf(pp[j], carry, hl[j]); unsigned gw_ = gpre[j]; asm volatile("" : "+v"(gw_)); const float gv = __uint_as_float(gw_ << 16);
+            hcar = row_last_(hend);
+#pragma unroll
+            for (int j = 0; j < 8; ++j) { const float hv = __builtin_fmaf(pp[j], carry, hl[j]); const float gv = u2f(gcur[j] << 16);
                 const float yv = hv * gv * fast_sigmoid(gv);
                 y_base[(size_t)(t0 + sc_sg * 8 + j) * DMIX + sc_c] = (bf16)(pk2(yv, 0.f) & 0xffffu); }
         }
 #pragma unroll
         for (int i = 0; i < 4; ++i) { const int id = tid + 512 * i, row = id >> 4, cc = id & 15; *(LAS u32x4*)(XT + (3 + row) * XROW + cc * 16) = pf[i]; }
         if (tid < 48) *(LAS u32x4*)(XT + (tid >> 4) * XROW + (tid & 15) * 16) = pfh;
+#pragma unroll
+        for (int j = 0; j < 8; ++j) gcur[j] = gnext[j];
     }
     LDS_BARRIER();
 }
@@ -598,9 +626,18 @@
     }
 #pragma unroll
     for (int i = 0; i < 5; ++i) { const int id = tid + 512 * i, row = id >> 5, cc = id & 31; *(LAS u32x4*)(XP + row * PROW + cc * 16) = pf[i]; }
+    u32x2 gp[4][2];
+    {
+        const int tile = bi * 8, b = tile >> 6, t0 = (tile & 63) * 64;
+        const bf16* gp_base0 = PROJ + (size_t)(b * SEQ) * NPROJ + 3072 + g * 256;
+#pragma unroll
+        for (int tb = 0; tb < 4; ++tb)
+#pragma unroll
+            for (int nb = 0; nb < 2; ++nb) { gp[tb][nb] = *(const u32x2*)(gp_base0 + (size_t)(t0 + tb * 16 + fr) * NPROJ + wv * 32 + nb * 16 + 4 * fq);
+                asm volatile("" : "+v"(gp[tb][nb])); }
+    }
     for (int it = 0; it < 8; ++it) {
         const int tile = bi * 8 + it, b = tile >> 6, t0 = (tile & 63) * 64;
-        const bf16* gp_base = PROJ + (size_t)(b * SEQ) * NPROJ + 3072 + g * 256;
         bf16* y_base = YCAT + (size_t)(b * SEQ) * DMIX + 1024 + g * 256;
         LDS_BARRIER();
         {
@@ -610,11 +647,15 @@
             for (int i = 0; i < 5; ++i) { const int id = tid + 512 * i, row = id >> 5, cc = id & 31, t = t02 - 16 + row;
                 const u32x4 v = *(const u32x4*)(xp_base + (size_t)(t < 0 ? 0 : t) * NPROJ + cc * 8); pf[i] = (t < 0) ? (u32x4){0u, 0u, 0u, 0u} : v; }
         }
-        u32x2 gp[4][2];
-#pragma unroll
-        for (int tb = 0; tb < 4; ++tb)
-#pragma unroll
-            for (int nb = 0; nb < 2; ++nb) gp[tb][nb] = *(const u32x2*)(gp_base + (size_t)(t0 + tb * 16 + fr) * NPROJ + wv * 32 + nb * 16 + 4 * fq);
+        u32x2 gpn[4][2];
+        {
+            const int tile2 = bi * 8 + ((it + 1 < 8) ? it + 1 : it), b2 = tile2 >> 6, t02 = (tile2 & 63) * 64;
+            const bf16* gp_base2 = PROJ + (size_t)(b2 * SEQ) * NPROJ + 3072 + g * 256;
+#pragma unroll
+            for (int tb = 0; tb < 4; ++tb)
+#pragma unroll
+                for (int nb = 0; nb < 2; ++nb) gpn[tb][nb] = *(const u32x2*)(gp_base2 + (size_t)(t02 + tb * 16 + fr) * NPROJ + wv * 32 + nb * 16 + 4 * fq);
+        }
         {
             float s[8];
 #pragma unroll
@@ -657,6 +698,10 @@
         }
 #pragma unroll
         for (int i = 0; i < 5; ++i) { const int id = tid + 512 * i, row = id >> 5, cc = id & 31; *(LAS u32x4*)(XP + row * PROW + cc * 16) = pf[i]; }
+#pragma unroll
+        for (int tb = 0; tb < 4; ++tb)
+#pragma unroll
+            for (int nb = 0; nb < 2; ++nb) gp[tb][nb] = gpn[tb][nb];
     }
     LDS_BARRIER();
 }
@@ -686,7 +731,7 @@
     cg::grid_group grid = cg::this_grid();
     volatile LAS unsigned* bst = (volatile LAS unsigned*)(lds + LDS_BST_OFF);
     if (threadIdx.x < 4) bst[threadIdx.x] = 0u;
-    __syncthreads();
+    sync_threads_();
     XcdBarrier xbar = xcd_barrier_post((unsigned*)(a.ws + WS_CTL), bst);
 #define GRID_BAR() do { if (a.ph_hi - a.ph_lo > 64) grid.sync(); else xcd_barrier(xbar); } while (0)
     for (int ph = a.ph_lo; ph < a.ph_hi; ++ph) {
@@ -721,6 +766,10 @@
     }
 }
 
+#if defined(__HIP_DEVICE_COMPILE__)
+#pragma clang attribute pop
+#endif
+
 extern "C" void kernel_launch(void* const* d_in, const int* in_sizes, int n_in, void* d_out, int out_size, void* d_ws, size_t ws_size, hipStream_t stream) {
     static int grid = 0;
     if (grid == 0) {
```
